# Kernel tuning notes

Hardware: AMD Instinct MI355X
Metric: run time of the kernel (lower is better)

## Reference

```python
"""Bidirectional hybrid encoder trunk: DEPTH interleaved layers.

Even layers use 2-D neighbourhood attention over the (ROWS x GRID_W) token grid.
Odd layers use a multi-scale centred pooling mixer (PoolFormer style).
Every layer is followed by a SwiGLU FFN and a gated per-layer input embedding
(Gemma-3n style). Pre-RMSNorm, plain residual adds, one final RMSNorm.

Inputs:  x (BATCH, SEQ, D_MODEL) float32, p (DEPTH, BATCH, SEQ, PLE_DIM) float32,
         plus per-layer parameters.
Output:  (BATCH, SEQ, D_MODEL)
"""
import jax, jax.numpy as jnp
from jax import lax

D_MODEL = 2048
BATCH = 4
SEQ = 2048
DEPTH = 4

GRID_W = 64
N_HEADS = 64
HEAD_DIM = D_MODEL // N_HEADS
WIN_H = 8
WIN_W = 16
POOL_WINDOWS = (2, 4, 8, 16)
N_GROUPS = len(POOL_WINDOWS)
GROUP_CH = D_MODEL // N_GROUPS
D_FF = ((8 * D_MODEL + 3 * 256 - 1) // (3 * 256)) * 256
PLE_DIM = 256
N_MIXERS = 2
N_ATTN = (DEPTH + 1) // 2
N_POOL = DEPTH // 2
RMS_EPS = 1e-6


def rms_norm(x, g):
    xf = x.astype(jnp.float32)
    y = xf * lax.rsqrt(jnp.mean(xf * xf, axis=-1, keepdims=True) + RMS_EPS)
    return (y * g.astype(jnp.float32)).astype(x.dtype)


def neighbourhood_attention(h, w_qkv, b_qkv, w_o, rpb):
    """2-D neighbourhood attention; h (B, S, D), rpb (H, 2*WIN_H-1, 2*WIN_W-1)."""
    B, S, _ = h.shape
    rows = S // GRID_W
    kh = min(WIN_H, rows)
    qkv = (h @ w_qkv + b_qkv).reshape(B, S, 3, N_HEADS, HEAD_DIM)
    q = qkv[:, :, 0] * (HEAD_DIM ** -0.5)
    k = qkv[:, :, 1]
    v = qkv[:, :, 2]

    qc = jnp.arange(GRID_W)[:, None]
    kc = jnp.arange(GRID_W)[None, :]
    c_start = jnp.clip(qc - WIN_W // 2, 0, GRID_W - WIN_W)
    col_mask = (kc >= c_start) & (kc < c_start + WIN_W)
    dc_idx = jnp.clip(kc - qc, -(WIN_W - 1), WIN_W - 1) + (WIN_W - 1)
    mask = jnp.broadcast_to(col_mask[:, None, :], (GRID_W, kh, GRID_W)).reshape(GRID_W, kh * GRID_W)
    neg = jnp.finfo(jnp.float32).min

    def row_block(r):
        r_start = jnp.clip(r - kh // 2, 0, rows - kh)
        qb = lax.dynamic_slice_in_dim(q, r * GRID_W, GRID_W, axis=1)
        kb = lax.dynamic_slice_in_dim(k, r_start * GRID_W, kh * GRID_W, axis=1)
        vb = lax.dynamic_slice_in_dim(v, r_start * GRID_W, kh * GRID_W, axis=1)
        dr_idx = r_start + jnp.arange(kh) - r + (WIN_H - 1)
        bias = rpb[:, dr_idx[None, :, None], dc_idx[:, None, :]]
        bias = bias.reshape(N_HEADS, GRID_W, kh * GRID_W).astype(jnp.float32)
        s = jnp.einsum('bqhd,bkhd->bhqk', qb, kb).astype(jnp.float32) + bias[None]
        s = jnp.where(mask[None, None], s, neg)
        pr = jax.nn.softmax(s, axis=-1).astype(vb.dtype)
        return jnp.einsum('bhqk,bkhd->bqhd', pr, vb)

    o = lax.map(row_block, jnp.arange(rows))
    o = jnp.transpose(o, (1, 0, 2, 3, 4)).reshape(B, S, N_HEADS * HEAD_DIM)
    return o @ w_o


def multiscale_pool(h, w_pool, scale):
    """Centred mean pooling (windows 2/4/8/16 per channel group) minus identity,
    per-group linear map, per-channel scale. h (B, S, D)."""
    B, S, D = h.shape
    hf = h.astype(jnp.float32)
    csum = jnp.concatenate([jnp.zeros((B, 1, D), jnp.float32), lax.cumsum(hf, axis=1)], axis=1)
    csum = csum.reshape(B, S + 1, N_GROUPS, GROUP_CH)
    t = jnp.arange(S)
    means = []
    for g, w in enumerate(POOL_WINDOWS):
        lo = jnp.clip(t - w // 2, 0, S)
        hi = jnp.clip(t + w - w // 2, 0, S)
        cnt = (hi - lo).astype(jnp.float32)
        cg = csum[:, :, g]
        seg = jnp.take(cg, hi, axis=1) - jnp.take(cg, lo, axis=1)
        means.append(seg / cnt[None, :, None])
    pooled = jnp.stack(means, axis=2)
    mixed = (pooled - hf.reshape(B, S, N_GROUPS, GROUP_CH)).astype(h.dtype)
    out = jnp.einsum('bsgc,gce->bsge', mixed, w_pool).reshape(B, S, D)
    return out * scale


def swiglu(h, w_gate, w_up, w_down):
    return (jax.nn.silu(h @ w_gate) * (h @ w_up)) @ w_down


def setup_inputs(seed: int = 0) -> dict:
    key = jax.random.key(seed)
    ks = jax.random.split(key, 24)
    f32 = jnp.float32
    nrm = lambda k, shape, s: jax.random.normal(k, shape, f32) * s
    gain = lambda k, shape: 1.0 + 0.01 * jax.random.normal(k, shape, f32)
    return {
        "x": nrm(ks[0], (BATCH, SEQ, D_MODEL), 1.0),
        "p": nrm(ks[1], (DEPTH, BATCH, SEQ, PLE_DIM), 1.0),
        "attn_norm_g": gain(ks[2], (N_ATTN, D_MODEL)),
        "w_qkv": nrm(ks[3], (N_ATTN, D_MODEL, 3 * D_MODEL), D_MODEL ** -0.5),
        "b_qkv": nrm(ks[4], (N_ATTN, 3 * D_MODEL), 0.01),
        "w_o": nrm(ks[5], (N_ATTN, D_MODEL, D_MODEL), D_MODEL ** -0.5),
        "rpb": nrm(ks[6], (N_ATTN, N_HEADS, 2 * WIN_H - 1, 2 * WIN_W - 1), 0.1),
        "pool_norm_g": gain(ks[7], (N_POOL, D_MODEL)),
        "w_pool": nrm(ks[8], (N_POOL, N_GROUPS, GROUP_CH, GROUP_CH), GROUP_CH ** -0.5),
        "pool_scale": 1.0 + 0.1 * jax.random.normal(ks[9], (N_POOL, D_MODEL), f32),
        "ffn_norm_g": gain(ks[10], (DEPTH, D_MODEL)),
        "w_gate": nrm(ks[11], (DEPTH, D_MODEL, D_FF), D_MODEL ** -0.5),
        "w_up": nrm(ks[12], (DEPTH, D_MODEL, D_FF), D_MODEL ** -0.5),
        "w_down": nrm(ks[13], (DEPTH, D_FF, D_MODEL), D_FF ** -0.5),
        "ple_norm_g": gain(ks[14], (DEPTH, D_MODEL)),
        "w_ple_gate": nrm(ks[15], (DEPTH, D_MODEL, D_MODEL), D_MODEL ** -0.5),
        "b_ple_gate": nrm(ks[16], (DEPTH, D_MODEL), 0.01),
        "w_ple_proj": nrm(ks[17], (DEPTH, PLE_DIM, D_MODEL), PLE_DIM ** -0.5),
        "final_norm_g": gain(ks[18], (D_MODEL,)),
    }


def reference(x, p, attn_norm_g, w_qkv, b_qkv, w_o, rpb, pool_norm_g, w_pool, pool_scale,
              ffn_norm_g, w_gate, w_up, w_down, ple_norm_g, w_ple_gate, b_ple_gate,
              w_ple_proj, final_norm_g):
    for i in range(DEPTH):
        j = i // N_MIXERS
        if i % N_MIXERS == 0:
            x = x + neighbourhood_attention(rms_norm(x, attn_norm_g[j]), w_qkv[j], b_qkv[j], w_o[j], rpb[j])
        else:
            x = x + multiscale_pool(rms_norm(x, pool_norm_g[j]), w_pool[j], pool_scale[j])
        x = x + swiglu(rms_norm(x, ffn_norm_g[i]), w_gate[i], w_up[i], w_down[i])
        gate = jax.nn.sigmoid(rms_norm(x, ple_norm_g[i]) @ w_ple_gate[i] + b_ple_gate[i])
        x = x + (p[i] @ w_ple_proj[i]) * gate
    return rms_norm(x, final_norm_g)
```

## Files before the change

### kernel.hip

```cpp
#include <hip/hip_runtime.h>
#include <hip/hip_cooperative_groups.h>
#include <cstdio>
#include <cstdint>
namespace cg = cooperative_groups;

#define LAS __attribute__((address_space(3)))
typedef unsigned short bf16_t;
typedef short bf16x8 __attribute__((ext_vector_type(8)));
typedef float f32x4 __attribute__((ext_vector_type(4)));
typedef unsigned u32x4 __attribute__((ext_vector_type(4)));
typedef unsigned u32x2 __attribute__((ext_vector_type(2)));

constexpr int D = 2048, NTOK = 8192, SEQ = 2048, DFF = 5632, PLE = 256, NH = 64, HD = 32, DEPTH = 4;
constexpr float RMS_EPS = 1e-6f;
constexpr float LOG2E = 1.4426950408889634f;
constexpr float QSCALE = 0.17677669529663687f * LOG2E;

constexpr size_t MiB = 1u << 20;
constexpr size_t WS_WQK = 0;
constexpr size_t WS_WV = WS_WQK + 32 * MiB;
constexpr size_t WS_WO = WS_WV + 16 * MiB;
constexpr size_t WS_WPOOL = WS_WO + 16 * MiB;
constexpr size_t WS_WGU = WS_WPOOL + 4 * MiB;
constexpr size_t WS_WD = WS_WGU + 176 * MiB;
// ... 107 lines not shown
                    const f32x4 v0 = acc[ai][bj][m][0] * rv[bj][0] + br, v1 = acc[ai][bj][m][1] * rv[bj][1] + br;
                    u32x4 w; w.x = cvt_pk_bf16(v0[0], v0[1]); w.y = cvt_pk_bf16(v0[2], v0[3]); w.z = cvt_pk_bf16(v1[0], v1[1]); w.w = cvt_pk_bf16(v1[2], v1[3]);
                    *(u32x4*)(rowp + bj * HALF) = w;
                }
            }
    }
};

struct EpiResid {
    bf16_t* x16; float* ssq_out;
    __device__ __forceinline__ void operator()(Acc& acc, const Unit& u, int wr, int wc, int fr, int fq) const {
        const int row0 = u.pm * BM + wr * 64 + fr, col0 = u.pn * BM + wc * 32 + 8 * fq;
        const size_t base = (size_t)row0 * D + col0;
        u32x4 xv[4][2];
        float ssv[8];
#define ER_LOAD(ai) _Pragma("unroll") for (int m = 0; m < 4; ++m) _Pragma("unroll") for (int bj = 0; bj < 2; ++bj) xv[m][bj] = *(const u32x4*)(x16 + base + (size_t)((ai) * HALF + m * 16) * D + bj * HALF);
#define ER_ADD(ai) _Pragma("unroll") for (int m = 0; m < 4; ++m) _Pragma("unroll") for (int bj = 0; bj < 2; ++bj) { const u32x4 w = xv[m][bj]; \
            acc[ai][bj][m][0] += (f32x4){h_lo(w.x), h_hi(w.x), h_lo(w.y), h_hi(w.y)}; acc[ai][bj][m][1] += (f32x4){h_lo(w.z), h_hi(w.z), h_lo(w.w), h_hi(w.w)}; }
#define ER_STORE(ai) _Pragma("unroll") for (int m = 0; m < 4; ++m) { float ss = 0.f; _Pragma("unroll") for (int bj = 0; bj < 2; ++bj) { \
            const f32x4 x0 = acc[ai][bj][m][0], x1 = acc[ai][bj][m][1]; \
            u32x4 w; w.x = cvt_pk_f16(x0[0], x0[1]); w.y = cvt_pk_f16(x0[2], x0[3]); w.z = cvt_pk_f16(x1[0], x1[1]); w.w = cvt_pk_f16(x1[2], x1[3]); \
            *(u32x4*)(x16 + base + (size_t)((ai) * HALF + m * 16) * D + bj * HALF) = w; \
            ss += (x0[0] * x0[0] + x0[1] * x0[1]) + (x0[2] * x0[2] + x0[3] * x0[3]) + (x1[0] * x1[0] + x1[1] * x1[1]) + (x1[2] * x1[2] + x1[3] * x1[3]); } \
            ssv[(ai) * 4 + m] = ss; }
        ER_LOAD(0); ER_ADD(0); ER_LOAD(1); ER_STORE(0); ER_ADD(1); ER_STORE(1);
#undef ER_LOAD
#undef ER_ADD
#undef ER_STORE
#pragma unroll
        for (int q = 0; q < 8; ++q) { ssv[q] += __shfl_xor(ssv[q], 16); }
#pragma unroll
        for (int q = 0; q < 8; ++q) { ssv[q] += __shfl_xor(ssv[q], 32); }
        if (fq == 0) {
#pragma unroll
            for (int q = 0; q < 8; ++q) ssq_add(ssq_out + row0 + (q >> 2) * HALF + (q & 3) * 16, ssv[q]);
        }
    }
};

struct EpiGU {
    bf16_t* O; const float* ssq;
    __device__ __forceinline__ void operator()(const Acc& acc, const Unit& u, int wr, int wc, int fr, int fq) const {
        const int row0 = u.pm * BM + wr * 64 + fr, col0 = u.pn * HALF + wc * 32 + 8 * fq;
        float rrv[8];
#pragma unroll
        for (int q = 0; q < 8; ++q) rrv[q] = ssq[row0 + (q >> 2) * HALF + (q & 3) * 16];
#pragma unroll
        for (int ai = 0; ai < 2; ++ai)
#pragma unroll
            for (int m = 0; m < 4; ++m) {
                const int row = row0 + ai * HALF + m * 16;
                const float rr = rms_r(rrv[ai * 4 + m]);
                float r[8];
#pragma unroll
                for (int n = 0; n < 2; ++n)
#pragma unroll
                    for (int j = 0; j < 4; ++j) {
                        const float g = acc[ai][0][m][n][j] * rr, up = acc[ai][1][m][n][j] * rr;
                        r[n * 4 + j] = g * __builtin_amdgcn_rcpf(1.f + __builtin_amdgcn_exp2f(-g * LOG2E)) * up;
                    }
                u32x4 w; w.x = cvt_pk_bf16(r[0], r[1]); w.y = cvt_pk_bf16(r[2], r[3]); w.z = cvt_pk_bf16(r[4], r[5]); w.w = cvt_pk_bf16(r[6], r[7]);
                *(u32x4*)(O + (size_t)row * DFF + col0) = w;
            }
    }
};

struct EpiPle {
    const bf16_t* xin16; bf16_t* xout16; const bf16_t* pp; const float* bias; const float* ssq_in; float* ssq_out;
    __device__ __forceinline__ void operator()(Acc& acc, const Unit& u, int wr, int wc, int fr, int fq) const {
        const int row0 = u.pm * BM + wr * 64 + fr, col0 = u.pn * BM + wc * 32 + 8 * fq;
        const size_t base = (size_t)row0 * D + col0;
        f32x4 bv[2][2];
#pragma unroll
        for (int bj = 0; bj < 2; ++bj)
#pragma unroll
            for (int n = 0; n < 2; ++n) bv[bj][n] = *(const f32x4*)(bias + col0 + bj * HALF + 4 * n);
        float rrv[8], ssv[8];
#pragma unroll
        for (int q = 0; q < 8; ++q) rrv[q] = ssq_in[row0 + (q >> 2) * HALF + (q & 3) * 16];
        u32x4 xv[2][2], pv[2][2];
#define EP_LOAD(ai, mp) _Pragma("unroll") for (int mm = 0; mm < 2; ++mm) _Pragma("unroll") for (int bj = 0; bj < 2; ++bj) { const size_t off = base + (size_t)((ai) * HALF + (2 * (mp) + mm) * 16) * D + bj * HALF; \
            xv[mm][bj] = *(const u32x4*)(xin16 + off); pv[mm][bj] = *(const u32x4*)(pp + off); }
#define EP_ADD(ai, mp) _Pragma("unroll") for (int mm = 0; mm < 2; ++mm) { const int m = 2 * (mp) + mm; const float rr = rms_r(rrv[(ai) * 4 + m]); _Pragma("unroll") for (int bj = 0; bj < 2; ++bj) { \
            const u32x4 pw = pv[mm][bj], xw = xv[mm][bj]; \
            const f32x4 p0 = {bf_lo(pw.x), bf_hi(pw.x), bf_lo(pw.y), bf_hi(pw.y)}, p1 = {bf_lo(pw.z), bf_hi(pw.z), bf_lo(pw.w), bf_hi(pw.w)}; \
            const f32x4 a0 = acc[ai][bj][m][0] * rr + bv[bj][0], a1 = acc[ai][bj][m][1] * rr + bv[bj][1]; \
            f32x4 x0 = {h_lo(xw.x), h_hi(xw.x), h_lo(xw.y), h_hi(xw.y)}, x1 = {h_lo(xw.z), h_hi(xw.z), h_lo(xw.w), h_hi(xw.w)}; \
            _Pragma("unroll") for (int j = 0; j < 4; ++j) { \
                x0[j] += p0[j] * __builtin_amdgcn_rcpf(1.f + __builtin_amdgcn_exp2f(-a0[j] * LOG2E)); \
                x1[j] += p1[j] * __builtin_amdgcn_rcpf(1.f + __builtin_amdgcn_exp2f(-a1[j] * LOG2E)); } \
            acc[ai][bj][m][0] = x0; acc[ai][bj][m][1] = x1; } }
#define EP_STORE(ai, mp) _Pragma("unroll") for (int mm = 0; mm < 2; ++mm) { const int m = 2 * (mp) + mm; float ss = 0.f; _Pragma("unroll") for (int bj = 0; bj < 2; ++bj) { \
            const f32x4 x0 = acc[ai][bj][m][0], x1 = acc[ai][bj][m][1]; \
            u32x4 w; w.x = cvt_pk_f16(x0[0], x0[1]); w.y = cvt_pk_f16(x0[2], x0[3]); w.z = cvt_pk_f16(x1[0], x1[1]); w.w = cvt_pk_f16(x1[2], x1[3]); \
            *(u32x4*)(xout16 + base + (size_t)((ai) * HALF + m * 16) * D + bj * HALF) = w; \
            ss += (x0[0] * x0[0] + x0[1] * x0[1]) + (x0[2] * x0[2] + x0[3] * x0[3]) + (x1[0] * x1[0] + x1[1] * x1[1]) + (x1[2] * x1[2] + x1[3] * x1[3]); } \
            ssv[(ai) * 4 + m] = ss; }
        EP_LOAD(0, 0); EP_ADD(0, 0); EP_LOAD(0, 1); EP_STORE(0, 0); EP_ADD(0, 1); EP_LOAD(1, 0); EP_STORE(0, 1); EP_ADD(1, 0); EP_LOAD(1, 1); EP_STORE(1, 0); EP_ADD(1, 1); EP_STORE(1, 1);
#undef EP_LOAD
#undef EP_ADD
#undef EP_STORE
#pragma unroll
        for (int q = 0; q < 8; ++q) { ssv[q] += __shfl_xor(ssv[q], 16); }
#pragma unroll
        for (int q = 0; q < 8; ++q) { ssv[q] += __shfl_xor(ssv[q], 32); }
        if (fq == 0) {
#pragma unroll
            for (int q = 0; q < 8; ++q) ssq_add(ssq_out + row0 + (q >> 2) * HALF + (q & 3) * 16, ssv[q]);
        }
    }
};

template <bool F16, class Epi>
__device__ __forceinline__ void gemm_phase(LAS unsigned char* lds, const Gemm g, const StaticOrder& S, const Epi& E, int wave_s) {
    const int tid = tid_now(wave_s);
    const int wid = __builtin_amdgcn_readfirstlane(tid >> 6), lane = tid & 63, wr = wid >> 2, wc = wid & 3, fr = lane & 15, fq = lane >> 4;
    const int K = g.K, nt = K / BK, lda = g.lda;
    unsigned voffA[2], voffB[2];
#pragma unroll
    for (int i = 0; i < 2; ++i) { int R, C; stage_rc(tid * 16 + i * 8192, R, C); const int Rb = (R & ~31) + perm32(R & 31);
        voffA[i] = (unsigned)(R * lda + C) * 2u; voffB[i] = (unsigned)(Rb * K + C) * 2u; }
    const size_t kstep = (size_t)(BK * 2);
    const size_t hstepA = (size_t)HALF * lda * 2, hstepB = (size_t)HALF * K * 2;
    const size_t tstepA = 2 * hstepA, tstepB = 2 * hstepB;
    const unsigned ldsw = (unsigned)wid * 1024u;
    const int aoff = lds_byte(wr * 64 + fr, fq * 8), boff = lds_byte(wc * 32 + fr, fq * 8);
#define PG8_SA(b, h) (((b) * 2 + (h)) * HTB)
#define PG8_SB(b, h) ((4 + (b) * 2 + (h)) * HTB)
#define PG8_STAGE(bufoff, gbase, voff) do { _Pragma("unroll") for (int _i = 0; _i < 2; ++_i) \
        __builtin_amdgcn_global_load_lds((const unsigned*)((const char*)(gbase) + (voff)[_i]), (LAS unsigned*)(lds + (bufoff) + ldsw + _i * 8192), 16, 0, 0); } while (0)
#define PG8_LDA(dst, b, h) do { _Pragma("unroll") for (int m = 0; m < 4; ++m) _Pragma("unroll") for (int k = 0; k < 2; ++k) dst[m][k] = *(const LAS bf16x8*)(lds + PG8_SA(b, h) + aoff + m * 2048 + k * 1024); } while (0)
#define PG8_LDB(dst, b, h) do { _Pragma("unroll") for (int n = 0; n < 2; ++n) _Pragma("unroll") for (int k = 0; k < 2; ++k) dst[n][k] = *(const LAS bf16x8*)(lds + PG8_SB(b, h) + boff + n * 2048 + k * 1024); } while (0)
#define PG8_MMA(ai, bj, At, Bt) do { __builtin_amdgcn_s_setprio(1); _Pragma("unroll") for (int m = 0; m < 4; ++m) _Pragma("unroll") for (int n = 0; n < 2; ++n) _Pragma("unroll") for (int k = 0; k < 2; ++k) \
        acc[ai][bj][m][n] = F16 ? __builtin_amdgcn_mfma_f32_16x16x32_f16(__builtin_bit_cast(h16x8, Bt[n][k]), __builtin_bit_cast(h16x8, At[m][k]), acc[ai][bj][m][n], 0, 0, 0) \
                                : __builtin_amdgcn_mfma_f32_16x16x32_bf16(Bt[n][k], At[m][k], acc[ai][bj][m][n], 0, 0, 0); __builtin_amdgcn_s_setprio(0); } while (0)
#define PG8_WAIT_V(n) asm volatile("s_waitcnt vmcnt(" #n ")" ::: "memory")
#define PG8_WAIT_L(n) asm volatile("s_waitcnt lgkmcnt(" #n ")" ::: "memory")
#define PG8_BAR __builtin_amdgcn_s_barrier()
#define PG8_SCHED __builtin_amdgcn_sched_barrier(0)
#define PG8_AOFF(u) ((size_t)(u).pm * tstepA + (size_t)(((u).pn >> g.agrp_shift) * g.agrp_cols) * 2)
    Unit cur, nxt; int ui = 0;
    if (!S.next(0, cur)) return;
    f32x4 acc[2][2][4][2];
#pragma unroll
    for (int a = 0; a < 2; ++a)
#pragma unroll
        for (int b = 0; b < 2; ++b)
#pragma unroll
            for (int m = 0; m < 4; ++m)
#pragma unroll
                for (int n = 0; n < 2; ++n) acc[a][b][m][n] = (f32x4){0.f, 0.f, 0.f, 0.f};
    bf16x8 At[4][2], B0[2][2], B1[2][2];
    const char* cA = (const char*)g.A + PG8_AOFF(cur); const char* cB = (const char*)g.Bt + (size_t)cur.pn * tstepB;
    PG8_STAGE(PG8_SB(0, 0), cB, voffB); PG8_STAGE(PG8_SB(0, 1), cB + hstepB, voffB); PG8_STAGE(PG8_SA(0, 0), cA, voffA); PG8_STAGE(PG8_SA(0, 1), cA + hstepA, voffA);
    if (wr == 1) PG8_BAR;
    PG8_WAIT_V(2); PG8_BAR;
    PG8_STAGE(PG8_SB(1, 0), cB + kstep, voffB); PG8_STAGE(PG8_SA(1, 0), cA + kstep, voffA); PG8_STAGE(PG8_SB(1, 1), cB + hstepB + kstep, voffB);
    PG8_WAIT_V(6); PG8_BAR;
    for (;;) {
        const bool has_next = S.next(ui + 1, nxt);
        const char* nA = has_next ? (const char*)g.A + PG8_AOFF(nxt) : cA; const char* nB = has_next ? (const char*)g.Bt + (size_t)nxt.pn * tstepB : cB;
        for (int t = 0; t < nt; t += 2) {
            const bool last = (t == nt - 2);
            const char* a1 = cA + (size_t)(t + 1) * kstep;
            const char* a2 = last ? nA : cA + (size_t)(t + 2) * kstep; const char* b2 = last ? nB : cB + (size_t)(t + 2) * kstep;
            const char* a3 = a2 + kstep; const char* b3 = b2 + kstep;
            PG8_LDB(B0, 0, 0); PG8_LDB(B1, 0, 1); PG8_SCHED; PG8_LDA(At, 0, 0); PG8_STAGE(PG8_SA(1, 1), a1 + hstepA, voffA);
            PG8_WAIT_V(8); PG8_WAIT_L(0); PG8_BAR; PG8_MMA(0, 0, At, B0); PG8_MMA(0, 1, At, B1); PG8_BAR; PG8_SCHED;
            PG8_LDA(At, 0, 1); PG8_STAGE(PG8_SB(0, 0), b2, voffB); PG8_STAGE(PG8_SB(0, 1), b2 + hstepB, voffB); PG8_STAGE(PG8_SA(0, 0), a2, voffA);
            PG8_WAIT_V(8); PG8_WAIT_L(0); PG8_BAR; PG8_MMA(1, 0, At, B0); PG8_MMA(1, 1, At, B1); PG8_BAR; PG8_SCHED;
            PG8_LDB(B0, 1, 0); PG8_LDB(B1, 1, 1); PG8_SCHED; PG8_LDA(At, 1, 0); PG8_STAGE(PG8_SA(0, 1), a2 + hstepA, voffA);
            PG8_WAIT_V(8); PG8_WAIT_L(0); PG8_BAR; PG8_MMA(0, 0, At, B0); PG8_MMA(0, 1, At, B1); PG8_BAR; PG8_SCHED;
            PG8_LDA(At, 1, 1); PG8_STAGE(PG8_SB(1, 0), b3, voffB); PG8_STAGE(PG8_SB(1, 1), b3 + hstepB, voffB); PG8_STAGE(PG8_SA(1, 0), a3, voffA);
            PG8_WAIT_V(8); PG8_WAIT_L(0); PG8_BAR; PG8_MMA(1, 0, At, B0); PG8_MMA(1, 1, At, B1); PG8_BAR; PG8_SCHED;
        }
        if (wr == 0) PG8_BAR;
        E(acc, cur, wr, wc, fr, fq);
        if (!has_next) break;
#pragma unroll
        for (int a = 0; a < 2; ++a)
#pragma unroll
            for (int b = 0; b < 2; ++b)
#pragma unroll
                for (int m = 0; m < 4; ++m)
#pragma unroll
                    for (int n = 0; n < 2; ++n) acc[a][b][m][n] = (f32x4){0.f, 0.f, 0.f, 0.f};
        cur = nxt; cA = nA; cB = nB; ++ui;
        if (wr == 1) PG8_BAR;
    }
    PG8_WAIT_V(0);
    PG8_BAR;
#undef PG8_SA
#undef PG8_SB
#undef PG8_STAGE
#undef PG8_LDA
#undef PG8_LDB
#undef PG8_MMA
#undef PG8_WAIT_V
#undef PG8_WAIT_L
#undef PG8_BAR
#undef PG8_SCHED
#undef PG8_AOFF
}
}

using pg8::cvt_pk_bf16;

__device__ __forceinline__ float wave_sum(float v) {
#pragma unroll
    for (int o = 1; o < 64; o <<= 1) v += __shfl_xor(v, o);
    return v;
}

__device__ __forceinline__ void conv_item(const float* __restrict__ W, int N, bf16_t* __restrict__ WT, int ldk, int mode, int row_off, int n_lo, int nblk,
                                          const float* __restrict__ sn, const float* __restrict__ gk, float sc, int f16, LAS float* scr, int item, int lane) {
    const int kb = item / nblk, nb = item % nblk, k0 = 64 * kb, n0 = n_lo + 32 * nb;
    const float s = sc * (sn ? sn[n0 + (lane & 31)] : 1.f);
    const float* wp = W + (size_t)(k0 + (lane >> 5)) * N + n0 + (lane & 31);
    float v[32];
#pragma unroll
    for (int i = 0; i < 32; ++i) v[i] = __builtin_nontemporal_load(wp + (size_t)(2 * i) * N);
#pragma unroll
    for (int i = 0; i < 32; ++i) scr[(2 * i + (lane >> 5)) * 33 + (lane & 31)] = v[i] * s;
    asm volatile("s_waitcnt lgkmcnt(0)" ::: "memory");
    const int c = lane & 7;
    f32x4 g0 = {1.f, 1.f, 1.f, 1.f}, g1 = g0;
    if (gk) { g0 = *(const f32x4*)(gk + k0 + 8 * c); g1 = *(const f32x4*)(gk + k0 + 8 * c + 4); }
    const int nn0 = n0 - n_lo;
    const int drow0 = (mode == 0) ? row_off + nn0 : 256 * (nn0 >> 7) + 128 * (mode - 1) + (nn0 & 127);
#pragma unroll
    for (int j = 0; j < 4; ++j) { const int n = (lane >> 3) + 8 * j; const LAS float* sp = scr + (8 * c) * 33 + n;
        const float e0 = sp[0 * 33] * g0[0], e1 = sp[1 * 33] * g0[1], e2 = sp[2 * 33] * g0[2], e3 = sp[3 * 33] * g0[3], e4 = sp[4 * 33] * g1[0], e5 = sp[5 * 33] * g1[1], e6 = sp[6 * 33] * g1[2], e7 = sp[7 * 33] * g1[3];
        u32x4 o;
        if (f16) { o.x = pg8::cvt_pk_f16(e0, e1); o.y = pg8::cvt_pk_f16(e2, e3); o.z = pg8::cvt_pk_f16(e4, e5); o.w = pg8::cvt_pk_f16(e6, e7); }
        else { o.x = cvt_pk_bf16(e0, e1); o.y = cvt_pk_bf16(e2, e3); o.z = cvt_pk_bf16(e4, e5); o.w = cvt_pk_bf16(e6, e7); }
        *(u32x4*)(WT + (size_t)(drow0 + n) * ldk + k0 + 8 * c) = o; }
    asm volatile("s_waitcnt lgkmcnt(0)" ::: "memory");
}
__device__ __forceinline__ void conv_mat(const float* W, int K, int N, bf16_t* WT, int mode, int row_off, int n_lo, int n_hi, const float* sn, const float* gk, float sc, int f16,
                                         LAS float* scr, int& rot, int gw, int NGW, int lane) {
    const int nblk = (n_hi - n_lo) >> 5, nitems = (K >> 6) * nblk;
    int it = gw - rot; if (it < 0) it += NGW;
    for (; it < nitems; it += NGW) conv_item(W, N, WT, K, mode, row_off, n_lo, nblk, sn, gk, sc, f16, scr, it, lane);
    rot = (rot + nitems) % NGW;
}

__device__ __forceinline__ void xb_ssq_phase(const float* __restrict__ x, bf16_t* __restrict__ xb, float* __restrict__ ssq, int gw, int NGW, int lane) {
    for (int m = gw; m < NTOK; m += NGW) {
        const f32x4* xr = (const f32x4*)(x + (size_t)m * D) + lane;
        f32x4 v[8]; float s = 0.f;
#pragma unroll
        for (int j = 0; j < 8; ++j) { v[j] = xr[64 * j]; s += (v[j].x * v[j].x + v[j].y * v[j].y) + (v[j].z * v[j].z + v[j].w * v[j].w); }
        s = wave_sum(s);
        u32x2* o8 = (u32x2*)(xb + (size_t)m * D) + lane;
#pragma unroll
        for (int j = 0; j < 8; ++j) { u32x2 w; w.x = pg8::cvt_pk_f16(v[j].x, v[j].y); w.y = pg8::cvt_pk_f16(v[j].z, v[j].w); o8[64 * j] = w; }
        if (lane == 0) ssq[m] = s;
    }
}
__device__ __forceinline__ void final_norm_phase(const bf16_t* __restrict__ x16, const float* __restrict__ ssq, const float* __restrict__ g, float* __restrict__ out, int gtid, int nthr) {
    for (int idx = gtid; idx < NTOK * (D / 8); idx += nthr) {
        const int row = idx >> 8, c8 = (idx & 255) * 8;
        const float r = pg8::rms_r(ssq[row]);
        const u32x4 w = ((const u32x4*)x16)[idx];
        const f32x4 g0 = *(const f32x4*)(g + c8), g1 = *(const f32x4*)(g + c8 + 4);
        f32x4* o = (f32x4*)(out + (size_t)row * D + c8);
        o[0] = (f32x4){pg8::h_lo(w.x), pg8::h_hi(w.x), pg8::h_lo(w.y), pg8::h_hi(w.y)} * r * g0;
        o[1] = (f32x4){pg8::h_lo(w.z), pg8::h_hi(w.z), pg8::h_lo(w.w), pg8::h_hi(w.w)} * r * g1;
    }
}

__device__ __forceinline__ void poolmix_phase(const bf16_t* __restrict__ XB, const float* __restrict__ ssq, const float* __restrict__ g, bf16_t* __restrict__ MX, int gtid, int nthr) {
    for (int idx = gtid; idx < NTOK * (D / 8); idx += nthr) {
        const int tg = idx >> 8, ch = (idx & 255) * 8, grp = ch >> 9, w = 2 << grp;
        const int t = tg & (SEQ - 1);
        const int lo = max(t - (w >> 1), 0), hi = min(t + w - (w >> 1), SEQ);
        float a[8];
#pragma unroll
        for (int e = 0; e < 8; ++e) a[e] = 0.f;
        const bf16_t* base = XB + (size_t)(tg - t) * D + ch;
        const float* sb = ssq + (tg - t);
        for (int tt = lo; tt < hi; ++tt) {
            const u32x4 v = *(const u32x4*)(base + (size_t)tt * D);
            const float r = pg8::rms_r(sb[tt]);
            a[0] += pg8::h_lo(v.x) * r; a[1] += pg8::h_hi(v.x) * r; a[2] += pg8::h_lo(v.y) * r; a[3] += pg8::h_hi(v.y) * r;
            a[4] += pg8::h_lo(v.z) * r; a[5] += pg8::h_hi(v.z) * r; a[6] += pg8::h_lo(v.w) * r; a[7] += pg8::h_hi(v.w) * r;
        }
        const float inv = 1.f / (float)(hi - lo), rs = pg8::rms_r(sb[t]);
        const u32x4 sv = *(const u32x4*)(base + (size_t)t * D);
        const f32x4 g0 = *(const f32x4*)(g + ch), g1 = *(const f32x4*)(g + ch + 4);
        u32x4 o;
        o.x = cvt_pk_bf16((a[0] * inv - pg8::h_lo(sv.x) * rs) * g0[0], (a[1] * inv - pg8::h_hi(sv.x) * rs) * g0[1]);
        o.y = cvt_pk_bf16((a[2] * inv - pg8::h_lo(sv.y) * rs) * g0[2], (a[3] * inv - pg8::h_hi(sv.y) * rs) * g0[3]);
        o.z = cvt_pk_bf16((a[4] * inv - pg8::h_lo(sv.z) * rs) * g1[0], (a[5] * inv - pg8::h_hi(sv.z) * rs) * g1[1]);
        o.w = cvt_pk_bf16((a[6] * inv - pg8::h_lo(sv.w) * rs) * g1[2], (a[7] * inv - pg8::h_hi(sv.w) * rs) * g1[3]);
        *(u32x4*)(MX + (size_t)tg * D + ch) = o;
    }
}

__device__ __forceinline__ f32x4 mfma16(bf16x8 a, bf16x8 b, f32x4 c) { return __builtin_amdgcn_mfma_f32_16x16x32_bf16(a, b, c, 0, 0, 0); }

constexpr int AT_K = 0, AT_V = 61440, AT_B = 122880, AT_BCOPY = 3840 + 64;

__device__ __forceinline__ void attn_qblock(const bf16_t* __restrict__ QK, bf16_t* __restrict__ O, LAS unsigned char* lds,
                                            size_t tok0, int r, int r_start, int il0, int j, int h, int ql, int fq) {
    const int cs = (j == 0) ? 0 : (j == 1) ? 8 : (j == 2) ? 24 : 32;
    const int qc = 16 * j + ql;
    const int c_start = min(max(qc - 8, 0), 48);
    const size_t qtok = tok0 + (size_t)r * 64 + qc;
    const bf16x8 qf = *(const bf16x8*)(QK + qtok * 4096 + h * 32 + fq * 8);
    const int t = cs + 8 * (ql >> 2) + (ql & 3);
    const LAS unsigned char* kp = lds + AT_K + (il0 * 64 + t) * 64 + ((fq ^ ((t >> 3) & 3)) * 16);
    const int x0 = cs + 8 * fq - qc + 31;
    const LAS unsigned char* bp = lds + AT_B + (x0 & 3) * AT_BCOPY + ((r_start - r + 7) * 64 + (x0 & ~3)) * 4;
    const LAS unsigned char* vp = lds + AT_V + (il0 * 32 + ql) * 128 + ((((cs >> 3) + fq) ^ ((ql >> 1) & 7)) * 16);
    const int kc0 = cs + 8 * fq - c_start;
    f32x4 sx[8], sy[8];
#pragma unroll
    for (int i = 0; i < 8; ++i) {
        const bf16x8 kx = *(const LAS bf16x8*)(kp + i * 4096), ky = *(const LAS bf16x8*)(kp + i * 4096 + 256);
        const f32x4 z = {0.f, 0.f, 0.f, 0.f};
        sx[i] = mfma16(kx, qf, z); sy[i] = mfma16(ky, qf, z);
    }
    float mx = -INFINITY;
#pragma unroll
    for (int i = 0; i < 8; ++i) {
        const f32x4 b0 = *(const LAS f32x4*)(bp + i * 256), b1 = *(const LAS f32x4*)(bp + i * 256 + 16);
#pragma unroll
        for (int e = 0; e < 4; ++e) {
            const float v = ((unsigned)(kc0 + e) < 16u) ? sx[i][e] + b0[e] : -INFINITY;
            const float w = ((unsigned)(kc0 + e + 4) < 16u) ? sy[i][e] + b1[e] : -INFINITY;
            sx[i][e] = v; sy[i][e] = w; mx = fmaxf(mx, fmaxf(v, w));
        }
    }
    mx = fmaxf(mx, __shfl_xor(mx, 16)); mx = fmaxf(mx, __shfl_xor(mx, 32));
    float l = 0.f;
    f32x4 o0 = {0.f, 0.f, 0.f, 0.f}, o1 = {0.f, 0.f, 0.f, 0.f};
#pragma unroll
    for (int i = 0; i < 8; ++i) {
        float p[8];
#pragma unroll
        for (int e = 0; e < 4; ++e) { p[e] = __builtin_amdgcn_exp2f(sx[i][e] - mx); p[e + 4] = __builtin_amdgcn_exp2f(sy[i][e] - mx); }
        l += ((p[0] + p[1]) + (p[2] + p[3])) + ((p[4] + p[5]) + (p[6] + p[7]));
        u32x4 pw; pw.x = cvt_pk_bf16(p[0], p[1]); pw.y = cvt_pk_bf16(p[2], p[3]); pw.z = cvt_pk_bf16(p[4], p[5]); pw.w = cvt_pk_bf16(p[6], p[7]);
        const bf16x8 pf = __builtin_bit_cast(bf16x8, pw);
        const bf16x8 v0 = *(const LAS bf16x8*)(vp + i * 4096), v1 = *(const LAS bf16x8*)(vp + i * 4096 + 2048);
        o0 = mfma16(v0, pf, o0); o1 = mfma16(v1, pf, o1);
    }
    l += __shfl_xor(l, 16); l += __shfl_xor(l, 32);
    const float inv = 1.f / l;
    bf16_t* op = O + qtok * D + h * 32 + 4 * fq;
    u32x2 w0, w1;
    w0.x = cvt_pk_bf16(o0[0] * inv, o0[1] * inv); w0.y = cvt_pk_bf16(o0[2] * inv, o0[3] * inv);
    w1.x = cvt_pk_bf16(o1[0] * inv, o1[1] * inv); w1.y = cvt_pk_bf16(o1[2] * inv, o1[3] * inv);
    *(u32x2*)op = w0; *(u32x2*)(op + 16) = w1;
}

__device__ __forceinline__ void attn_phase(const bf16_t* __restrict__ QK, const bf16_t* __restrict__ VT, const float* __restrict__ rpb, bf16_t* O, LAS unsigned char* lds, int tid, int wave, int lane) {
    const int ql = lane & 15, fq = lane >> 4;
    for (int u = blockIdx.x; u < 1024; u += gridDim.x) {
        const int h = (u & 7) * 8 + ((u >> 3) & 7), rg = (u >> 6) & 3, b = u >> 8;
        const int r_lo = min(max(8 * rg - 4, 0), 24), r_hi = min(max(8 * rg + 3, 0), 24) + 7, nrows = r_hi - r_lo + 1;
        const size_t tok0 = (size_t)b * SEQ;
        {
            const bf16_t* src = QK + (tok0 + (size_t)r_lo * 64) * 4096 + 2048 + h * 32;
            for (int idx = tid; idx < nrows * 256; idx += NWAVES * 64) {
                const int it = idx >> 2, ch = idx & 3, tt = it & 63;
                const u32x4 v = *(const u32x4*)(src + (size_t)it * 4096 + ch * 8);
                *(LAS u32x4*)(lds + AT_K + it * 64 + ((ch ^ ((tt >> 3) & 3)) * 16)) = v;
            }
        }
        {
            const int d = tid >> 4;
            const bf16_t* src = VT + (size_t)(h * 32 + d) * NTOK + tok0 + (size_t)r_lo * 64;
            for (int ic = tid & 15; ic < nrows * 8; ic += 16) {
                const u32x4 v = *(const u32x4*)(src + ic * 8);
                *(LAS u32x4*)(lds + AT_V + ((ic >> 3) * 32 + d) * 128 + (((ic & 7) ^ ((d >> 1) & 7)) * 16)) = v;
            }
        }
        for (int idx = tid; idx < 4 * 960; idx += NWAVES * 64) {
            const int c = idx / 960, rem = idx - c * 960, dr = rem >> 6, x = rem & 63, xi = x - 16 + c;
            *(LAS float*)(lds + AT_B + c * AT_BCOPY + rem * 4) = (xi >= 0 && xi < 31) ? rpb[(h * 15 + dr) * 31 + xi] * LOG2E : 0.f;
        }
        __syncthreads();
        {
            const int r = 8 * rg + wave, r_start = min(max(r - 4, 0), 24), il0 = r_start - r_lo;
#pragma unroll 1
            for (int j = 0; j < 4; ++j) attn_qblock(QK, O, lds, tok0, r, r_start, il0, j, h, ql, fq);
        }
        __syncthreads();
    }
}

#define XB_TMO      128
#define XB_XCNT(j)  (256  + 64 * (j))
#define XB_XSUB(j)  (1280 + 64 * (j))
#define XB_XGEN(j)  (2304 + 64 * (j))
#define XB_TOP      3328
#define XB_TOPGEN   3392
#define XCD_BAR_WORDS 3456
#define XB_SPIN_CAP (1u << 22)
__device__ __forceinline__ unsigned xb_ld(unsigned* p)              { return __hip_atomic_load(p, __ATOMIC_RELAXED, __HIP_MEMORY_SCOPE_AGENT); }
__device__ __forceinline__ unsigned xb_add(unsigned* p, unsigned v) { return __hip_atomic_fetch_add(p, v, __ATOMIC_RELAXED, __HIP_MEMORY_SCOPE_AGENT); }
__device__ __forceinline__ unsigned xb_xcc_id() { return (unsigned)__builtin_amdgcn_s_getreg((3 << 11) | 20) & 0xFu; }
#define XB_SPIN(cond, bar) do { unsigned _sp = 0; while (cond) { __builtin_amdgcn_s_sleep(1); \
    if ((++_sp & 255u) == 0u) { if (xb_ld(&(bar)[XB_TMO])) break; if (_sp > XB_SPIN_CAP) { atomicAdd(&(bar)[XB_TMO], 1u); break; } } } } while (0)
struct XcdBarrier { unsigned* bar; unsigned x; volatile LAS unsigned* st; };
__device__ __forceinline__ void xcd_barrier_complete(unsigned* bar, unsigned x, unsigned& nloc, unsigned& nx) {
    const unsigned G = gridDim.x * gridDim.y * gridDim.z;
    unsigned sum, cnt, mine, sp = 0u;
    for (;;) {
        sum = 0u; cnt = 0u; mine = 0u;
#pragma unroll
        for (unsigned j = 0; j < 16; ++j) { const unsigned c = xb_ld(&bar[XB_XCNT(j)]); sum += c; cnt += (c > 0u) ? 1u : 0u; mine = (j == x) ? c : mine; }
        if (sum == G) break;
        __builtin_amdgcn_s_sleep(1);
        if ((++sp & 255u) == 0u) { if (xb_ld(&bar[XB_TMO])) break; if (sp > XB_SPIN_CAP) { atomicAdd(&bar[XB_TMO], 1u); break; } }
    }
    nloc = mine > 0u ? mine : 1u; nx = cnt > 0u ? cnt : 1u;
}
__device__ __forceinline__ void xcd_barrier(const XcdBarrier& b, bool tid0) {
    asm volatile("s_waitcnt vmcnt(0)" ::: "memory");
    __syncthreads();
    if (tid0) {
        unsigned* bar = b.bar;
        __builtin_amdgcn_s_waitcnt(0);
        unsigned nloc = b.st[0], nx = b.st[1];
        if (nloc == 0u) { xcd_barrier_complete(bar, b.x, nloc, nx); b.st[0] = nloc; b.st[1] = nx; }
        const unsigned old = xb_add(&bar[XB_XSUB(b.x)], 1u);
        const unsigned gen = old / nloc;
        if (old + 1u == (gen + 1u) * nloc) {
            __builtin_amdgcn_fence(__ATOMIC_RELEASE, "agent");
            asm volatile("s_waitcnt vmcnt(0)" ::: "memory");
            const unsigned og = xb_add(&bar[XB_TOP], 1u);
            const unsigned tg = og / nx;
            if (og + 1u == (tg + 1u) * nx) xb_add(&bar[XB_TOPGEN], 1u);
            else XB_SPIN(xb_ld(&bar[XB_TOPGEN]) == tg, bar);
            __builtin_amdgcn_fence(__ATOMIC_ACQUIRE, "agent");
            xb_add(&bar[XB_XGEN(b.x)], 1u);
            asm volatile("s_waitcnt vmcnt(0)" ::: "memory");
        } else {
            XB_SPIN(xb_ld(&bar[XB_XGEN(b.x)]) == gen, bar);
            __builtin_amdgcn_fence(__ATOMIC_ACQUIRE, "agent");
            asm volatile("s_waitcnt vmcnt(0)" ::: "memory");
        }
    }
    __syncthreads();
}

struct Args { const float* in[19]; float* out; unsigned char* ws; };

typedef const __attribute__((address_space(4))) Args* ArgsP;
__device__ __forceinline__ ArgsP get_args() { ArgsP p = (ArgsP)__builtin_amdgcn_kernarg_segment_ptr(); asm volatile("" : "+s"(p)); return p; }
#define WSP(off) ((bf16_t*)(A->ws + (off)))

__global__ void __launch_bounds__(NWAVES * 64, 2) fwd_megakernel(Args args_unused) {
    extern __shared__ __attribute__((aligned(16))) unsigned char lds_raw[];
    LAS unsigned char* lds = (LAS unsigned char*)lds_raw;
    cg::grid_group grid = cg::this_grid();
    const int G = gridDim.x;
    const int wave_s = __builtin_amdgcn_readfirstlane((int)threadIdx.x >> 6);
    volatile LAS unsigned* bar_st = (volatile LAS unsigned*)(lds + LDS_BYTES - 16);
    if (threadIdx.x == 0) { bar_st[0] = 0u; bar_st[1] = 0u; }
    __syncthreads();
#define GRID_BAR() do { ArgsP A_ = get_args(); XcdBarrier b_; b_.bar = (unsigned*)(A_->ws + WS_BAR); b_.x = xb_xcc_id(); b_.st = bar_st; xcd_barrier(b_, tid_now(wave_s) == 0); } while (0)
#define IDS() const int tid_ = tid_now(wave_s); const int lane = tid_ & 63, wave = wave_s; \
    const int gw = blockIdx.x * NWAVES + wave, NGW = gridDim.x * NWAVES, gtid = blockIdx.x * (NWAVES * 64) + tid_, nthr = gridDim.x * NWAVES * 64; (void)lane; (void)gw; (void)NGW; (void)gtid; (void)nthr;

    {
        ArgsP A = get_args(); IDS();
        LAS float* scr = (LAS float*)(lds + wave * 16384);
        int rot = 0;
#pragma unroll 1
        for (int j = 0; j < 2; ++j) {
            const float* wq = A->in[3] + (size_t)j * D * 3 * D; const float* ga = A->in[2] + j * D;
            conv_mat(wq, D, 3 * D, WSP(WS_WQK) + (size_t)j * 4096 * D, 0, 0, 0, 2048, nullptr, ga, QSCALE, 1, scr, rot, gw, NGW, lane);
            conv_mat(wq, D, 3 * D, WSP(WS_WQK) + (size_t)j * 4096 * D, 0, 2048, 2048, 4096, nullptr, ga, 1.f, 1, scr, rot, gw, NGW, lane);
            conv_mat(wq, D, 3 * D, WSP(WS_WV) + (size_t)j * D * D, 0, 0, 4096, 6144, nullptr, ga, 1.f, 1, scr, rot, gw, NGW, lane);
            conv_mat(A->in[5] + (size_t)j * D * D, D, D, WSP(WS_WO) + (size_t)j * D * D, 0, 0, 0, D, nullptr, nullptr, 1.f, 0, scr, rot, gw, NGW, lane);
#pragma unroll 1
            for (int gI = 0; gI < 4; ++gI)
                conv_mat(A->in[8] + ((size_t)j * 4 + gI) * 512 * 512, 512, 512, WSP(WS_WPOOL) + (size_t)j * D * 512, 0, gI * 512, 0, 512, A->in[9] + j * D + gI * 512, nullptr, 1.f, 0, scr, rot, gw, NGW, lane);
        }
#pragma unroll 1
        for (int i = 0; i < DEPTH; ++i) {
            bf16_t* wgu_t = WSP(WS_WGU) + (size_t)i * 2 * DFF * D;
            conv_mat(A->in[11] + (size_t)i * D * DFF, D, DFF, wgu_t, 1, 0, 0, DFF, nullptr, A->in[10] + i * D, 1.f, 1, scr, rot, gw, NGW, lane);
            conv_mat(A->in[12] + (size_t)i * D * DFF, D, DFF, wgu_t, 2, 0, 0, DFF, nullptr, A->in[10] + i * D, 1.f, 1, scr, rot, gw, NGW, lane);
            if (i == 0) {
                conv_mat(A->in[13] + (size_t)i * DFF * D, DFF, D, WSP(WS_WD) + (size_t)i * D * DFF, 0, 0, 0, D, nullptr, nullptr, 1.f, 0, scr, rot, gw, NGW, lane);
                conv_mat(A->in[15] + (size_t)i * D * D, D, D, WSP(WS_WPG) + (size_t)i * D * D, 0, 0, 0, D, nullptr, A->in[14] + i * D, 1.f, 1, scr, rot, gw, NGW, lane);
            }
            conv_mat(A->in[17] + (size_t)i * PLE * D, PLE, D, WSP(WS_WPP) + (size_t)i * D * PLE, 0, 0, 0, D, nullptr, nullptr, 1.f, 0, scr, rot, gw, NGW, lane);
        }
        const f32x4* p4 = (const f32x4*)A->in[1]; u32x2* pb = (u32x2*)WSP(WS_PB);
        for (int idx = gtid; idx < DEPTH * NTOK * PLE / 4; idx += nthr) {
            const f32x4 v = p4[idx]; u32x2 w; w.x = cvt_pk_bf16(v.x, v.y); w.y = cvt_pk_bf16(v.z, v.w); pb[idx] = w;
        }
        float* ssq = (float*)(A->ws + WS_SSQ);
        for (int idx = gtid; idx < 12 * NTOK; idx += nthr) ssq[NTOK + idx] = 0.f;
        if (blockIdx.x == 0) for (int idx = tid_; idx < XCD_BAR_WORDS; idx += NWAVES * 64) ((unsigned*)(A->ws + WS_BAR))[idx] = 0u;
        xb_ssq_phase(A->in[0], WSP(WS_H), ssq, gw, NGW, lane);
    }
    grid.sync();
    { ArgsP A = get_args(); if (tid_now(wave_s) == 0) (void)xb_add((unsigned*)(A->ws + WS_BAR) + XB_XCNT(xb_xcc_id()), 1u); }

#define SSQ(n) ((float*)(A->ws + WS_SSQ) + (size_t)(n) * NTOK)
#define XBCUR WSP((i & 1) ? WS_H2 : WS_H)
#define XBNXT WSP((i & 1) ? WS_H : WS_H2)
#pragma unroll 1
    for (int i = 0; i < DEPTH; ++i) {
        const int j = i >> 1;
        if ((i & 1) == 0) {
            {
                ArgsP A = get_args();
                pg8::StaticOrder S; S.init(NTOK, 4096, G, (int)blockIdx.x);
                pg8::Gemm g{XBCUR, WSP(WS_WQK) + (size_t)j * 4096 * D, NTOK, 4096, D, D, 0, 0};
                pg8::EpiBf16 E{WSP(WS_QK), 4096, A->in[4] + j * 3 * D, SSQ(3 * i), 8, QSCALE};
                pg8::gemm_phase<true>(lds, g, S, E, wave_s);
            }
            {
                ArgsP A = get_args();
                pg8::StaticOrder S; S.init(D, NTOK, G, (int)blockIdx.x);
                pg8::Gemm g{WSP(WS_WV) + (size_t)j * D * D, XBCUR, D, NTOK, D, D, 0, 0};
                pg8::EpiVT E{WSP(WS_VT), A->in[4] + j * 3 * D + 4096, SSQ(3 * i)};
                pg8::gemm_phase<true>(lds, g, S, E, wave_s);
            }
            GRID_BAR();
            { ArgsP A = get_args(); IDS(); attn_phase(WSP(WS_QK), WSP(WS_VT), A->in[6] + (size_t)j * NH * 15 * 31, WSP(WS_O), lds, tid_, wave, lane); }
            GRID_BAR();
            {
                ArgsP A = get_args();
                pg8::StaticOrder S; S.init(NTOK, D, G, (int)blockIdx.x);
                pg8::Gemm g{WSP(WS_O), WSP(WS_WO) + (size_t)j * D * D, NTOK, D, D, D, 0, 0};
                pg8::EpiResid E{XBCUR, SSQ(3 * i + 1)};
                pg8::gemm_phase<false>(lds, g, S, E, wave_s);
            }
            GRID_BAR();
        } else {
            { ArgsP A = get_args(); IDS(); poolmix_phase(XBCUR, SSQ(3 * i), A->in[7] + j * D, WSP(WS_O), gtid, nthr); }
            GRID_BAR();
            {
                ArgsP A = get_args();
                pg8::StaticOrder S; S.init(NTOK, D, G, (int)blockIdx.x);
                pg8::Gemm g{WSP(WS_O), WSP(WS_WPOOL) + (size_t)j * D * 512, NTOK, D, 512, D, 1, 512};
                pg8::EpiResid E{XBCUR, SSQ(3 * i + 1)};
                pg8::gemm_phase<false>(lds, g, S, E, wave_s);
            }
            GRID_BAR();
        }
        {
            ArgsP A = get_args();
            pg8::StaticOrder S; S.init(NTOK, 2 * DFF, G, (int)blockIdx.x);
            pg8::Gemm g{XBCUR, WSP(WS_WGU) + (size_t)i * 2 * DFF * D, NTOK, 2 * DFF, D, D, 0, 0};
            pg8::EpiGU E{WSP(WS_ACT), SSQ(3 * i + 1)};
            pg8::gemm_phase<true>(lds, g, S, E, wave_s);
        }
        {
            ArgsP A = get_args();
            pg8::StaticOrder S; S.init(NTOK, D, G / 2, (int)blockIdx.x - G / 2);
            pg8::Gemm g{WSP(WS_PB) + (size_t)i * NTOK * PLE, WSP(WS_WPP) + (size_t)i * D * PLE, NTOK, D, PLE, PLE, 0, 0};
            pg8::EpiBf16 E{WSP(WS_PP), D, nullptr, nullptr, 0, 1.f};
            pg8::gemm_phase<false>(lds, g, S, E, wave_s);
        }
        if (i + 1 < DEPTH && (int)blockIdx.x >= G / 2) {
            ArgsP A = get_args(); IDS();
            LAS float* scr = (LAS float*)(lds + wave * 16384);
            int rot = 0;
            const int hgw = ((int)blockIdx.x - G / 2) * NWAVES + wave, hNGW = (G / 2) * NWAVES, n = i + 1;
            conv_mat(A->in[13] + (size_t)n * DFF * D, DFF, D, WSP(WS_WD) + (size_t)n * D * DFF, 0, 0, 0, D, nullptr, nullptr, 1.f, 0, scr, rot, hgw, hNGW, lane);
            conv_mat(A->in[15] + (size_t)n * D * D, D, D, WSP(WS_WPG) + (size_t)n * D * D, 0, 0, 0, D, nullptr, A->in[14] + n * D, 1.f, 1, scr, rot, hgw, hNGW, lane);
        }
        GRID_BAR();
        {
            ArgsP A = get_args();
            pg8::StaticOrder S; S.init(NTOK, D, G, (int)blockIdx.x);
            pg8::Gemm g{WSP(WS_ACT), WSP(WS_WD) + (size_t)i * D * DFF, NTOK, D, DFF, DFF, 0, 0};
            pg8::EpiResid E{XBCUR, SSQ(3 * i + 2)};
            pg8::gemm_phase<false>(lds, g, S, E, wave_s);
        }
        GRID_BAR();
        {
            ArgsP A = get_args();
            pg8::StaticOrder S; S.init(NTOK, D, G, (int)blockIdx.x);
            pg8::Gemm g{XBCUR, WSP(WS_WPG) + (size_t)i * D * D, NTOK, D, D, D, 0, 0};
            pg8::EpiPle E{XBCUR, XBNXT, WSP(WS_PP), A->in[16] + i * D, SSQ(3 * i + 2), SSQ(3 * i + 3)};
            pg8::gemm_phase<true>(lds, g, S, E, wave_s);
        }
        GRID_BAR();
    }
    { ArgsP A = get_args(); IDS(); final_norm_phase(WSP(WS_H), SSQ(12), A->in[18], A->out, gtid, nthr); }
}

extern "C" void kernel_launch(void* const* d_in, const int* in_sizes, int n_in, void* d_out, int out_size, void* d_ws, size_t ws_size, hipStream_t stream) {
    static int grid = 0;
    if (grid == 0) {
        if (n_in != 19 || out_size != NTOK * D || ws_size < WS_END) { fprintf(stderr, "kernel_launch: unexpected shapes (n_in %d, out %d, ws %zu < %zu)\n", n_in, out_size, ws_size, (size_t)WS_END); grid = -1; return; }
        int dev = 0, cus = 0, per_cu = 0;
        hipGetDevice(&dev);
        hipDeviceGetAttribute(&cus, hipDeviceAttributeMultiprocessorCount, dev);
        if (hipFuncSetAttribute((const void*)fwd_megakernel, hipFuncAttributeMaxDynamicSharedMemorySize, LDS_BYTES) != hipSuccess) { fprintf(stderr, "kernel_launch: hipFuncSetAttribute failed\n"); grid = -1; return; }
        if (hipOccupancyMaxActiveBlocksPerMultiprocessor(&per_cu, (const void*)fwd_megakernel, NWAVES * 64, LDS_BYTES) != hipSuccess || per_cu < 1) { fprintf(stderr, "kernel_launch: occupancy query failed (%d)\n", per_cu); (void)hipGetLastError(); per_cu = 1; }
        grid = cus * per_cu;
    }
    if (grid < 0) return;
    Args a{};
    for (int i = 0; i < 19; ++i) a.in[i] = (const float*)d_in[i];
    a.out = (float*)d_out; a.ws = (unsigned char*)d_ws;
    void* kargs[] = {&a};
    hipError_t e = hipLaunchCooperativeKernel((const void*)fwd_megakernel, dim3(grid), dim3(NWAVES * 64), kargs, LDS_BYTES, stream);
    if (e != hipSuccess) fprintf(stderr, "cooperative launch failed: %s (grid %d)\n", hipGetErrorString(e), grid);
}
```

Measured before the change: 3.405 ms.

## Prefetch next attention unit's K/V into registers during compute

The attention phase now loads the next work unit's K and V tiles from global memory into registers while the current unit computes, then writes them to LDS at the start of the next iteration. Q fragments for all four query blocks are loaded together up front, and the relative-position bias table is rebuilt only when the head changes. This aims to hide global-memory latency behind MFMA work, at the cost of more live registers (16 u32x4 plus 4 bf16x8 per thread), which may lower occupancy or cause spills.

```diff
diff --git a/kernel.hip b/kernel.hip
--- a/kernel.hip
+++ b/kernel.hip
@@ -433,13 +433,12 @@
 
 constexpr int AT_K = 0, AT_V = 61440, AT_B = 122880, AT_BCOPY = 3840 + 64;
 
-__device__ __forceinline__ void attn_qblock(const bf16_t* __restrict__ QK, bf16_t* __restrict__ O, LAS unsigned char* lds,
+__device__ __forceinline__ void attn_qblock(const bf16x8 qf, bf16_t* __restrict__ O, LAS unsigned char* lds,
                                             size_t tok0, int r, int r_start, int il0, int j, int h, int ql, int fq) {
     const int cs = (j == 0) ? 0 : (j == 1) ? 8 : (j == 2) ? 24 : 32;
     const int qc = 16 * j + ql;
     const int c_start = min(max(qc - 8, 0), 48);
     const size_t qtok = tok0 + (size_t)r * 64 + qc;
-    const bf16x8 qf = *(const bf16x8*)(QK + qtok * 4096 + h * 32 + fq * 8);
     const int t = cs + 8 * (ql >> 2) + (ql & 3);
     const LAS unsigned char* kp = lds + AT_K + (il0 * 64 + t) * 64 + ((fq ^ ((t >> 3) & 3)) * 16);
     const int x0 = cs + 8 * fq - qc + 31;
@@ -489,38 +488,49 @@
 
 __device__ __forceinline__ void attn_phase(const bf16_t* __restrict__ QK, const bf16_t* __restrict__ VT, const float* __restrict__ rpb, bf16_t* O, LAS unsigned char* lds, int tid, int wave, int lane) {
     const int ql = lane & 15, fq = lane >> 4;
-    for (int u = blockIdx.x; u < 1024; u += gridDim.x) {
-        const int h = (u & 7) * 8 + ((u >> 3) & 7), rg = (u >> 6) & 3, b = u >> 8;
-        const int r_lo = min(max(8 * rg - 4, 0), 24), r_hi = min(max(8 * rg + 3, 0), 24) + 7, nrows = r_hi - r_lo + 1;
+    u32x4 kreg[8], vreg[8];
+#define AT_UNIT(u_, h_, rg_, b_, rlo_, nr_) const int h_ = ((u_) & 7) * 8 + (((u_) >> 3) & 7), rg_ = ((u_) >> 6) & 3, b_ = (u_) >> 8; \
+        const int rlo_ = min(max(8 * rg_ - 4, 0), 24), nr_ = min(max(8 * rg_ + 3, 0), 24) + 7 - rlo_ + 1;
+#define AT_LOAD(u_) do { AT_UNIT(u_, h_, rg_, b_, rlo_, nr_) \
+        const char* kb_ = (const char*)(QK + ((size_t)b_ * SEQ + (size_t)rlo_ * 64) * 4096 + 2048 + h_ * 32);            \
+        _Pragma("unroll") for (int q = 0; q < 8; ++q) { if (tid + q * (NWAVES * 64) < nr_ * 256) kreg[q] = *(const u32x4*)(kb_ + (size_t)q * (128u * 8192u) + kvo); } \
+        const char* vb_ = (const char*)(VT + (size_t)h_ * 32 * NTOK + (size_t)b_ * SEQ + (size_t)rlo_ * 64); \
+        _Pragma("unroll") for (int q = 0; q < 8; ++q) { if ((tid & 15) + 16 * q < nr_ * 8) vreg[q] = *(const u32x4*)(vb_ + vvo + q * 256); } } while (0)
+    const unsigned kvo = (unsigned)(tid >> 2) * 8192u + (unsigned)(tid & 3) * 16u;
+    const unsigned vvo = (unsigned)(tid >> 4) * (unsigned)(NTOK * 2) + (unsigned)(tid & 15) * 16u;
+    int u = blockIdx.x, h_prev = -1;
+    if (u < 1024) AT_LOAD(u);
+    for (; u < 1024; u += gridDim.x) {
+        AT_UNIT(u, h, rg, b, r_lo, nrows)
         const size_t tok0 = (size_t)b * SEQ;
-        {
-            const bf16_t* src = QK + (tok0 + (size_t)r_lo * 64) * 4096 + 2048 + h * 32;
-            for (int idx = tid; idx < nrows * 256; idx += NWAVES * 64) {
-                const int it = idx >> 2, ch = idx & 3, tt = it & 63;
-                const u32x4 v = *(const u32x4*)(src + (size_t)it * 4096 + ch * 8);
-                *(LAS u32x4*)(lds + AT_K + it * 64 + ((ch ^ ((tt >> 3) & 3)) * 16)) = v;
-            }
-        }
-        {
-            const int d = tid >> 4;
-            const bf16_t* src = VT + (size_t)(h * 32 + d) * NTOK + tok0 + (size_t)r_lo * 64;
-            for (int ic = tid & 15; ic < nrows * 8; ic += 16) {
-                const u32x4 v = *(const u32x4*)(src + ic * 8);
-                *(LAS u32x4*)(lds + AT_V + ((ic >> 3) * 32 + d) * 128 + (((ic & 7) ^ ((d >> 1) & 7)) * 16)) = v;
-            }
-        }
-        for (int idx = tid; idx < 4 * 960; idx += NWAVES * 64) {
-            const int c = idx / 960, rem = idx - c * 960, dr = rem >> 6, x = rem & 63, xi = x - 16 + c;
-            *(LAS float*)(lds + AT_B + c * AT_BCOPY + rem * 4) = (xi >= 0 && xi < 31) ? rpb[(h * 15 + dr) * 31 + xi] * LOG2E : 0.f;
+#pragma unroll
+        for (int q = 0; q < 8; ++q) { const int idx = tid + q * (NWAVES * 64);
+            if (idx < nrows * 256) { const int it = idx >> 2, ch = idx & 3, tt = it & 63; *(LAS u32x4*)(lds + AT_K + it * 64 + ((ch ^ ((tt >> 3) & 3)) * 16)) = kreg[q]; } }
+#pragma unroll
+        for (int q = 0; q < 8; ++q) { const int ic = (tid & 15) + 16 * q, d = tid >> 4;
+            if (ic < nrows * 8) *(LAS u32x4*)(lds + AT_V + ((ic >> 3) * 32 + d) * 128 + (((ic & 7) ^ ((d >> 1) & 7)) * 16)) = vreg[q]; }
+        if (h != h_prev) {
+            for (int idx = tid; idx < 4 * 960; idx += NWAVES * 64) {
+                const int c = idx / 960, rem = idx - c * 960, dr = rem >> 6, x = rem & 63, xi = x - 16 + c;
+                *(LAS float*)(lds + AT_B + c * AT_BCOPY + rem * 4) = (xi >= 0 && xi < 31) ? rpb[(h * 15 + dr) * 31 + xi] * LOG2E : 0.f;
+            }
+            h_prev = h;
         }
         __syncthreads();
         {
             const int r = 8 * rg + wave, r_start = min(max(r - 4, 0), 24), il0 = r_start - r_lo;
+            bf16x8 qf[4];
+#pragma unroll
+            for (int j = 0; j < 4; ++j) qf[j] = *(const bf16x8*)(QK + (tok0 + (size_t)r * 64 + 16 * j + ql) * 4096 + h * 32 + fq * 8);
+            const int un = u + (int)gridDim.x;
+            if (un < 1024) AT_LOAD(un);
 #pragma unroll 1
-            for (int j = 0; j < 4; ++j) attn_qblock(QK, O, lds, tok0, r, r_start, il0, j, h, ql, fq);
+            for (int j = 0; j < 4; ++j) { const bf16x8 qj = (j == 0) ? qf[0] : (j == 1) ? qf[1] : (j == 2) ? qf[2] : qf[3]; attn_qblock(qj, O, lds, tok0, r, r_start, il0, j, h, ql, fq); }
         }
         __syncthreads();
     }
+#undef AT_UNIT
+#undef AT_LOAD
 }
 
 #define XB_TMO      128
```

Result: no change. 3.386 ms (median of 2 runs) (-0.6%).
